# Performance work log

Measured on AMD Instinct MI355X. Metric: run time of the kernel, lower is better.

Reference implementation:

```python
import jax
import jax.numpy as jnp
from jax import lax
import numpy as np

D_MODEL = 1024
BATCH = 4
SEQ = 4096
DEPTH = 4

SSM_WIDTH = D_MODEL // 2
SSM_GROUP = 16
SSM_GROUPS = SSM_WIDTH // SSM_GROUP
SSM_STATE = 64
DT_MIN = 1e-3
DT_MAX = 1e-1
CONV_CH = D_MODEL // 2
CONV_K = 3
HEAD_DIM = 64
N_HEADS = (D_MODEL // 2) // HEAD_DIM
N_KV_HEADS = 2
GQA = N_HEADS // N_KV_HEADS
ATTN_WIDTH = N_HEADS * HEAD_DIM
KV_WIDTH = N_KV_HEADS * HEAD_DIM
CMP_BLOCK = 32
SEL_BLOCK = 64
N_SELECT = 16
WINDOW = 512
CMP_HIDDEN = 256
Q_CHUNK = 64
FORCE_SCORE = 1e4
NSA_BRANCHES = 3
MIX_BRANCHES = 3
D_FF = -(-8 * D_MODEL // (3 * 256)) * 256
RMS_EPS = 1e-6
IN_WIDTH = SSM_WIDTH + 3 * CONV_CH + ATTN_WIDTH + 6 * KV_WIDTH + N_HEADS * NSA_BRANCHES + MIX_BRANCHES * D_MODEL


def rms_norm(x, g):
    xf = x.astype(jnp.float32)
    y = xf * lax.rsqrt(jnp.mean(xf * xf, axis=-1, keepdims=True) + RMS_EPS)
    return (y * g.astype(jnp.float32)).astype(x.dtype)


def masked_softmax(s, mask):
    s = jnp.where(mask, s, -jnp.inf)
    m = jnp.max(s, axis=-1, keepdims=True)
    m = jnp.where(jnp.isfinite(m), m, 0.0)
    e = jnp.exp(s - m)
    return e / jnp.maximum(jnp.sum(e, axis=-1, keepdims=True), 1e-30)


def split_projection(z):
    sizes = ([SSM_WIDTH, CONV_CH, CONV_CH, CONV_CH, ATTN_WIDTH] + [KV_WIDTH] * 6
             + [N_HEADS * NSA_BRANCHES, MIX_BRANCHES * D_MODEL])
    return jnp.split(z, np.cumsum(sizes)[:-1].tolist(), axis=-1)


def s5_mixer(u, lam_re, lam_im, b_re, b_im, c_re, c_im, d_skip, log_dt, w_glu):
    bsz, seq, _ = u.shape
    f32 = jnp.float32
    uf = u.astype(f32).reshape(bsz, seq, SSM_GROUPS, SSM_GROUP)
    lam = lax.complex(lam_re.astype(f32), lam_im.astype(f32))
    dt = jnp.exp(log_dt.astype(f32))[:, None]
    lam_bar = jnp.exp(lam * dt)
    b = lax.complex(b_re.astype(f32), b_im.astype(f32))
    b_bar = ((lam_bar - 1.0) / lam)[..., None] * b
    c = lax.complex(c_re.astype(f32), c_im.astype(f32))
    bu = jnp.einsum('bsgh,gph->bsgp', uf.astype(jnp.complex64), b_bar)
    a = jnp.broadcast_to(lam_bar, bu.shape)

    def combine(left, right):
        a_l, b_l = left
        a_r, b_r = right
        return a_r * a_l, a_r * b_l + b_r

    _, states = lax.associative_scan(combine, (a, bu), axis=1)
    y = jnp.einsum('bsgp,ghp->bsgh', states, c).real + d_skip.astype(f32).reshape(SSM_GROUPS, SSM_GROUP) * uf
    y = jax.nn.gelu(y.reshape(bsz, seq, SSM_WIDTH)).astype(u.dtype)
    y_lin, y_gate = jnp.split(y @ w_glu, 2, axis=-1)
    return y_lin * jax.nn.sigmoid(y_gate)


def short_conv_mixer(xin, gate_b, gate_c, conv_w, w_out):
    z = gate_c * xin
    z = lax.conv_general_dilated(z, conv_w[:, None, :], window_strides=(1,), padding=[(CONV_K - 1, 0)],
                                 dimension_numbers=('NWC', 'WIO', 'NWC'), feature_group_count=CONV_CH)
    return (gate_b * z) @ w_out


def nsa_mixer(q, k_cmp, v_cmp, k_sel, v_sel, k_win, v_win, gate_logits,
              q_norm_g, k_norm_g, cmp_pe, cmp_w1, cmp_w2, w_o):
    bsz, seq, _ = q.shape
    f32 = jnp.float32
    scale = HEAD_DIM ** -0.5
    pos = jnp.arange(seq)

    def heads(t, n):
        return t.reshape(bsz, seq, n, HEAD_DIM)

    q = rms_norm(heads(q, N_HEADS), q_norm_g).reshape(bsz, seq, N_KV_HEADS, GQA, HEAD_DIM)

    n_cmp = seq // CMP_BLOCK

    def compress(t, which):
        blocks = heads(t, N_KV_HEADS).reshape(bsz, n_cmp, CMP_BLOCK, N_KV_HEADS, HEAD_DIM) + cmp_pe[which][:, None, :]
        blocks = blocks.transpose(0, 1, 3, 2, 4).reshape(bsz, n_cmp, N_KV_HEADS, CMP_BLOCK * HEAD_DIM)
        return jax.nn.gelu(blocks @ cmp_w1[which]) @ cmp_w2[which]

    kc = rms_norm(compress(k_cmp, 0), k_norm_g[0])
    vc = compress(v_cmp, 1)
    s = jnp.einsum('bqhgd,bchd->bhgqc', q, kc).astype(f32) * scale
    cmp_end = (jnp.arange(n_cmp) + 1) * CMP_BLOCK - 1
    p_cmp = masked_softmax(s, cmp_end[None, :] <= pos[:, None])
    o_cmp = jnp.einsum('bhgqc,bchd->bqhgd', p_cmp.astype(vc.dtype), vc)

    n_blocks = seq // SEL_BLOCK
    n_top = min(N_SELECT, n_blocks)
    imp = jnp.sum(p_cmp, axis=2).reshape(bsz, N_KV_HEADS, seq, n_blocks, SEL_BLOCK // CMP_BLOCK).sum(-1)
    blk = jnp.arange(n_blocks)[None, :]
    cur = (pos // SEL_BLOCK)[:, None]
    forced = (blk == 0) | (blk == cur) | (blk == cur - 1)
    visible = blk * SEL_BLOCK <= pos[:, None]
    imp = jnp.where(forced, FORCE_SCORE, jnp.where(visible, imp, -jnp.inf))
    _, sel_idx = lax.top_k(imp, n_top)

    ks_blocks = rms_norm(heads(k_sel, N_KV_HEADS), k_norm_g[1]).reshape(
        bsz, n_blocks, SEL_BLOCK, N_KV_HEADS, HEAD_DIM).transpose(0, 3, 1, 2, 4)
    vs_blocks = heads(v_sel, N_KV_HEADS).reshape(
        bsz, n_blocks, SEL_BLOCK, N_KV_HEADS, HEAD_DIM).transpose(0, 3, 1, 2, 4)
    pad = ((0, 0), (WINDOW, 0), (0, 0), (0, 0))
    kw_pad = jnp.pad(rms_norm(heads(k_win, N_KV_HEADS), k_norm_g[2]), pad)
    vw_pad = jnp.pad(heads(v_win, N_KV_HEADS), pad)
    b_ix = jnp.arange(bsz)[:, None, None, None]
    h_ix = jnp.arange(N_KV_HEADS)[None, :, None, None]
    n_sel_keys = n_top * SEL_BLOCK

    def query_chunk(c):
        start = c * Q_CHUNK
        t = start + jnp.arange(Q_CHUNK)
        qc = lax.dynamic_slice_in_dim(q, start, Q_CHUNK, axis=1)
        idx = lax.dynamic_slice_in_dim(sel_idx, start, Q_CHUNK, axis=2)
        kg = ks_blocks[b_ix, h_ix, idx].reshape(bsz, N_KV_HEADS, Q_CHUNK, n_sel_keys, HEAD_DIM)
        vg = vs_blocks[b_ix, h_ix, idx].reshape(bsz, N_KV_HEADS, Q_CHUNK, n_sel_keys, HEAD_DIM)
        key_pos = (idx[..., None] * SEL_BLOCK + jnp.arange(SEL_BLOCK)).reshape(bsz, N_KV_HEADS, Q_CHUNK, n_sel_keys)
        s_sel = jnp.einsum('bqhgd,bhqkd->bhgqk', qc, kg).astype(f32) * scale
        p_sel = masked_softmax(s_sel, (key_pos <= t[:, None])[:, :, None])
        o_sel = jnp.einsum('bhgqk,bhqkd->bqhgd', p_sel.astype(vg.dtype), vg)
        kwc = lax.dynamic_slice_in_dim(kw_pad, start, Q_CHUNK + WINDOW, axis=1)
        vwc = lax.dynamic_slice_in_dim(vw_pad, start, Q_CHUNK + WINDOW, axis=1)
        wpos = (start - WINDOW + jnp.arange(Q_CHUNK + WINDOW))[None, :]
        wmask = (wpos <= t[:, None]) & (wpos > t[:, None] - WINDOW) & (wpos >= 0)
        s_win = jnp.einsum('bqhgd,bkhd->bhgqk', qc, kwc).astype(f32) * scale
        p_win = masked_softmax(s_win, wmask)
        o_win = jnp.einsum('bhgqk,bkhd->bqhgd', p_win.astype(vwc.dtype), vwc)
        return o_sel, o_win

    o_sel, o_win = lax.map(query_chunk, jnp.arange(seq // Q_CHUNK))

    def unchunk(o):
        return jnp.moveaxis(o, 0, 1).reshape(bsz, seq, N_KV_HEADS, GQA, HEAD_DIM)

    g = jax.nn.sigmoid(gate_logits.astype(f32)).reshape(bsz, seq, N_KV_HEADS, GQA, NSA_BRANCHES).astype(q.dtype)
    o = g[..., 0:1] * o_cmp + g[..., 1:2] * unchunk(o_sel) + g[..., 2:3] * unchunk(o_win)
    return o.reshape(bsz, seq, ATTN_WIDTH) @ w_o


def setup_inputs(seed: int = 0) -> dict:
    key = jax.random.key(seed)
    ks = jax.random.split(key, 24)
    f32 = jnp.float32
    nl, G, P, H = DEPTH, SSM_GROUPS, SSM_STATE, SSM_GROUP

    def nrm(k, shape, scale):
        return scale * jax.random.normal(k, shape, f32)

    return {
        'x': nrm(ks[0], (BATCH, SEQ, D_MODEL), 1.0),
        'mix_norm_g': 1.0 + nrm(ks[1], (nl, D_MODEL), 0.02),
        'w_in': nrm(ks[2], (nl, D_MODEL, IN_WIDTH), D_MODEL ** -0.5),
        'ssm_lam_re': -0.5 + nrm(ks[3], (nl, G, P), 0.01),
        'ssm_lam_im': jnp.pi * jnp.arange(P, dtype=f32) + nrm(ks[4], (nl, G, P), 0.01),
        'ssm_b_re': nrm(ks[5], (nl, G, P, H), (2 * H) ** -0.5),
        'ssm_b_im': nrm(ks[6], (nl, G, P, H), (2 * H) ** -0.5),
        'ssm_c_re': nrm(ks[7], (nl, G, H, P), 0.5 ** 0.5),
        'ssm_c_im': nrm(ks[8], (nl, G, H, P), 0.5 ** 0.5),
        'ssm_d': nrm(ks[9], (nl, SSM_WIDTH), 1.0),
        'ssm_log_dt': jax.random.uniform(ks[10], (nl, G), f32, float(np.log(DT_MIN)), float(np.log(DT_MAX))),
        'ssm_w_glu': nrm(ks[11], (nl, SSM_WIDTH, 2 * D_MODEL), SSM_WIDTH ** -0.5),
        'conv_w': nrm(ks[12], (nl, CONV_K, CONV_CH), CONV_K ** -0.5),
        'conv_w_out': nrm(ks[13], (nl, CONV_CH, D_MODEL), CONV_CH ** -0.5),
        'q_norm_g': 1.0 + nrm(ks[14], (nl, HEAD_DIM), 0.02),
        'k_norm_g': 1.0 + nrm(ks[15], (nl, NSA_BRANCHES, HEAD_DIM), 0.02),
        'cmp_pe': nrm(ks[16], (nl, 2, CMP_BLOCK, HEAD_DIM), 0.1),
        'cmp_w1': nrm(ks[17], (nl, 2, CMP_BLOCK * HEAD_DIM, CMP_HIDDEN), (CMP_BLOCK * HEAD_DIM) ** -0.5),
        'cmp_w2': nrm(ks[18], (nl, 2, CMP_HIDDEN, HEAD_DIM), CMP_HIDDEN ** -0.5),
        'nsa_w_o': nrm(ks[19], (nl, ATTN_WIDTH, D_MODEL), ATTN_WIDTH ** -0.5),
        'w_out': nrm(ks[20], (nl, D_MODEL, D_MODEL), D_MODEL ** -0.5),
        'ffn_norm_g': 1.0 + nrm(ks[21], (nl, D_MODEL), 0.02),
        'ffn_w_gate_up': nrm(ks[22], (nl, D_MODEL, 2 * D_FF), D_MODEL ** -0.5),
        'ffn_w_down': nrm(ks[23], (nl, D_FF, D_MODEL), D_FF ** -0.5),
    }


def reference(x, mix_norm_g, w_in, ssm_lam_re, ssm_lam_im, ssm_b_re, ssm_b_im, ssm_c_re, ssm_c_im,
              ssm_d, ssm_log_dt, ssm_w_glu, conv_w, conv_w_out, q_norm_g, k_norm_g, cmp_pe, cmp_w1,
              cmp_w2, nsa_w_o, w_out, ffn_norm_g, ffn_w_gate_up, ffn_w_down):
    bsz, seq, _ = x.shape
    for i in range(DEPTH):
        h = rms_norm(x, mix_norm_g[i])
        (u, c_b, c_c, c_x, q, k_c, v_c, k_s, v_s, k_w, v_w, nsa_gates, mix_gates) = split_projection(h @ w_in[i])
        y_ssm = s5_mixer(u, ssm_lam_re[i], ssm_lam_im[i], ssm_b_re[i], ssm_b_im[i], ssm_c_re[i], ssm_c_im[i],
                         ssm_d[i], ssm_log_dt[i], ssm_w_glu[i])
        y_conv = short_conv_mixer(c_x, c_b, c_c, conv_w[i], conv_w_out[i])
        y_attn = nsa_mixer(q, k_c, v_c, k_s, v_s, k_w, v_w, nsa_gates, q_norm_g[i], k_norm_g[i],
                           cmp_pe[i], cmp_w1[i], cmp_w2[i], nsa_w_o[i])
        gates = jax.nn.sigmoid(mix_gates.astype(jnp.float32)).astype(x.dtype).reshape(bsz, seq, MIX_BRANCHES, D_MODEL)
        mixed = gates[:, :, 0] * y_ssm + gates[:, :, 1] * y_conv + gates[:, :, 2] * y_attn
        x = x + mixed @ w_out[i]
        h = rms_norm(x, ffn_norm_g[i])
        f_gate, f_up = jnp.split(h @ ffn_w_gate_up[i], 2, axis=-1)
        x = x + (jax.nn.silu(f_gate) * f_up) @ ffn_w_down[i]
    return x
```

## Files before the change

kernel.hip:

```cpp
#include <hip/hip_runtime.h>
#include <hip/hip_cooperative_groups.h>
#include <stdint.h>
#include <cstdio>
#include <cstring>
namespace cg = cooperative_groups;

#ifndef MEGA
#define MEGA 1
#endif

typedef unsigned short bf16_t;
typedef short bf16x8 __attribute__((ext_vector_type(8)));
typedef float f32x4 __attribute__((ext_vector_type(4)));

#define T_TOK 16384
#define SEQL 4096
#define DM 1024
#define ZLD 6528
#define NIN 6424
#define DFF 2816
#define DEPTH 4
#define LDH 1088
#define LD5 576
#define LDA 2880
// ... 41 lines not shown
__device__ void conv_job(const float* __restrict__ src, int K, int Nsrc, int col0, int ncols, bf16_t* __restrict__ dst, int drow0, float* lt, int b0, int bs, int mode = 0) {
  const int tid = TIDX;
  const int kt = K >> 6, nt = (ncols + 63) >> 6;
  for (int tile = b0; tile < kt * nt; tile += bs) {
    const int tk = tile % kt, tn = tile / kt;
    const int nl = tid & 63, kl = tid >> 6;
    const int n = tn * 64 + nl;
#pragma unroll
    for (int i = 0; i < 16; ++i) {
      const int k = kl + 4 * i;
      int sc = col0 + n;
      if (mode == 1) { const int t = n >> 7, r = n & 127, wc = r >> 6, nn = (r & 63) >> 4, ii = r & 15; sc = ((nn < 2) ? 0 : DFF) + t * 64 + wc * 32 + (nn & 1) * 16 + ii; }
      float v = (n < ncols) ? src[(size_t)(tk * 64 + k) * Nsrc + sc] : 0.f;
      lt[nl * 65 + k] = v;
    }
    __syncthreads();
    const int k8 = (tid & 7) * 8, n2 = tid >> 3;
#pragma unroll
    for (int i = 0; i < 2; ++i) {
      const int nn = n2 + 32 * i;
      if (tn * 64 + nn < ncols) {
        const float* r = lt + nn * 65 + k8;
        uint4 w;
        w.x = pack2(r[0], r[1]); w.y = pack2(r[2], r[3]); w.z = pack2(r[4], r[5]); w.w = pack2(r[6], r[7]);
        *(uint4*)(dst + (size_t)(drow0 + tn * 64 + nn) * (K + 64) + tk * 64 + k8) = w;
      }
    }
    __syncthreads();
  }
}

__device__ void phase_convert(const Params& P, int layer, char* smem) {
  float* lt = (float*)smem;
  const int b0 = BIDX, bs = gridDim.x;
  const float* w_in = P.in[2] + (size_t)layer * DM * NIN;
  conv_job(w_in, DM, NIN, 0, 3328, P.Wt_in, 0, lt, b0, bs);
  conv_job(w_in, DM, NIN, 3352, 3072, P.Wt_in, ZC_MIX, lt, b0, bs);
  conv_job(w_in, DM, NIN, 3328, 24, P.Wt_in, ZC_NG, lt, b0, bs);
  conv_job(P.in[17] + (size_t)(layer * 2 + 0) * 2048 * 256, 2048, 256, 0, 256, P.Wt_c1, 0, lt, b0, bs);
  conv_job(P.in[17] + (size_t)(layer * 2 + 1) * 2048 * 256, 2048, 256, 0, 256, P.Wt_c1, 256, lt, b0, bs);
}
__device__ void phase_convert_late(const Params& P, int layer, char* smem, int b0, int bs) {
  float* lt = (float*)smem;
  conv_job(P.in[11] + (size_t)layer * 512 * 2048, 512, 2048, 0, 2048, P.Wt_glu, 0, lt, b0, bs);
  conv_job(P.in[13] + (size_t)layer * 512 * 1024, 512, 1024, 0, 1024, P.Wt_conv, 0, lt, b0, bs);
  conv_job(P.in[19] + (size_t)layer * 512 * 1024, 512, 1024, 0, 1024, P.Wt_o, 0, lt, b0, bs);
  conv_job(P.in[20] + (size_t)layer * 1024 * 1024, 1024, 1024, 0, 1024, P.Wt_out, 0, lt, b0, bs);
  conv_job(P.in[22] + (size_t)layer * 1024 * 5632, 1024, 5632, 0, 5632, P.Wt_gu, 0, lt, b0, bs, 1);
  conv_job(P.in[23] + (size_t)layer * DFF * 1024, DFF, 1024, 0, 1024, P.Wt_down, 0, lt, b0, bs);
}

__device__ void phase_rmsnorm(const float* __restrict__ xin, float* __restrict__ xcopy, const float* __restrict__ g, bf16_t* __restrict__ out) {
  const int lane = TIDX & 63, wave = TIDX >> 6;
  for (int tok = BIDX * 4 + wave; tok < T_TOK; tok += gridDim.x * 4) {
    const float4* xr = (const float4*)(xin + (size_t)tok * DM);
    float4 v[4];
    float ss = 0.f;
#pragma unroll
    for (int i = 0; i < 4; ++i) { v[i] = xr[lane + 64 * i]; ss += v[i].x * v[i].x + v[i].y * v[i].y + v[i].z * v[i].z + v[i].w * v[i].w; }
#pragma unroll
    for (int o = 32; o >= 1; o >>= 1) ss += __shfl_xor(ss, o);
    const float r = rsqrtf(ss * (1.0f / DM) + RMS_EPS);
    if (xcopy) {
      float4* xc = (float4*)(xcopy + (size_t)tok * DM);
#pragma unroll
      for (int i = 0; i < 4; ++i) xc[lane + 64 * i] = v[i];
    }
#pragma unroll
    for (int i = 0; i < 4; ++i) {
      const float4 gg = ((const float4*)g)[lane + 64 * i];
      uint2 w; w.x = pack2(v[i].x * r * gg.x, v[i].y * r * gg.y); w.y = pack2(v[i].z * r * gg.z, v[i].w * r * gg.w);
      *(uint2*)(out + (size_t)tok * LDH + (lane + 64 * i) * 4) = w;
    }
  }
}

template <bool A_GATHER = false>
__device__ __forceinline__ void gemm_main(const bf16_t* __restrict__ A, size_t lda, const bf16_t* __restrict__ Bt, int ldb, int K, f32x4 (&acc)[4][4], char* smem, size_t kstepA = 64) {
  const int tid = TIDX, lane = tid & 63, wave = tid >> 6, wr = wave >> 1, wc = wave & 1, l15 = lane & 15, q4 = lane >> 4;
  const int lrow = tid >> 3, lch = tid & 7;
  const bf16_t* ap = A_GATHER ? A : A + (size_t)lrow * lda + lch * 8;
  const bf16_t* bp = Bt + (size_t)lrow * ldb + lch * 8;
  const size_t sa = A_GATHER ? lda : (size_t)32 * lda, sb = (size_t)32 * ldb;
  typedef unsigned u32x4 __attribute__((ext_vector_type(4)));
  u32x4 ra0, ra1, ra2, ra3, rb0, rb1, rb2, rb3;
  u32x4 rc0, rc1, rc2, rc3, rd0, rd1, rd2, rd3;
  int nk = K >> 6;
  asm volatile("" : "+s"(nk));
  const int st_off = lds_off(lrow, lch);
  const int sw = (l15 >> 1) & 7;
  const int fr0 = l15 * 128 + (((q4 ^ (sw & 3)) << 4) | ((sw >> 2) << 6));
  const int a_off = wr * 8192 + fr0, b_off = 16384 + wc * 8192 + fr0;
#ifndef EXP_GL
#define EXP_GL 0
#endif
#ifndef EXP_LDSW
#define EXP_LDSW 0
#endif
#if EXP_GL
#define GLQ const volatile u32x4*
#define GLREP 2
#else
#define GLQ const u32x4*
#define GLREP 1
#endif
#if EXP_LDSW == 1
// ... 71 lines not shown
#define GLOAD(AP, BP) do { ra0 = *(const uint4*)(AP); ra1 = *(const uint4*)((AP) + sa); ra2 = *(const uint4*)((AP) + 2 * sa); ra3 = *(const uint4*)((AP) + 3 * sa); \
                           rb0 = *(const uint4*)(BP); rb1 = *(const uint4*)((BP) + sb); rb2 = *(const uint4*)((BP) + 2 * sb); rb3 = *(const uint4*)((BP) + 3 * sb); } while (0)
#define LSTORE(PS) do { *(uint4*)(PS) = ra0; *(uint4*)((PS) + 4096) = ra1; *(uint4*)((PS) + 8192) = ra2; *(uint4*)((PS) + 12288) = ra3; \
                        *(uint4*)((PS) + 16384) = rb0; *(uint4*)((PS) + 20480) = rb1; *(uint4*)((PS) + 24576) = rb2; *(uint4*)((PS) + 28672) = rb3; } while (0)
  GLOAD(ap, bp);
  LSTORE(smem + st_off);
  __syncthreads();
#pragma nounroll
  for (int kt = 0; kt < nk; ++kt) {
    const int bo = (kt & 1) * 32768;
    const bool more = kt + 1 < nk;
    if (more) { const bf16_t* ap2 = ap + (kt + 1) * 64; const bf16_t* bp2 = bp + (kt + 1) * 64; GLOAD(ap2, bp2); }
#pragma unroll
    for (int ks = 0; ks < 2; ++ks) {
      bf16x8 af[4], bfr[4];
      const char* pa = smem + bo + (a_off ^ (ks * 64));
      const char* pb = smem + bo + (b_off ^ (ks * 64));
#pragma unroll
      for (int m = 0; m < 4; ++m) af[m] = *(const bf16x8*)(pa + m * 2048);
#pragma unroll
      for (int n = 0; n < 4; ++n) bfr[n] = *(const bf16x8*)(pb + n * 2048);
#pragma unroll
      for (int m = 0; m < 4; ++m)
#pragma unroll
        for (int n = 0; n < 4; ++n) acc[m][n] = __builtin_amdgcn_mfma_f32_16x16x32_bf16(bfr[n], af[m], acc[m][n], 0, 0, 0);
    }
    if (more) { char* ps = smem + (bo ^ 32768) + st_off; LSTORE(ps); }
    __syncthreads();
  }
#undef GLOAD
#undef LSTORE
}

__device__ __forceinline__ void zero_acc(f32x4 (&acc)[4][4]) {
#pragma unroll
  for (int m = 0; m < 4; ++m)
#pragma unroll
    for (int n = 0; n < 4; ++n) acc[m][n] = (f32x4){0.f, 0.f, 0.f, 0.f};
}
__device__ __forceinline__ bool tile_coords(int u, int nN, int& tm, int& tn) {
  const int nfull = nN >> 3, full = nfull * 1024, xcd = u & 7;
  if (u < full) {
    const int loc = u >> 3, sb = loc >> 6, mi = loc & 7, ni = (loc >> 3) & 7;
    tm = xcd * 16 + (sb & 1) * 8 + mi; tn = (sb >> 1) * 8 + ni;
    return true;
  }
  const int loc = (u - full) >> 3;
  tm = xcd * 16 + (loc & 15); tn = nfull * 8 + (loc >> 4);
  return (loc >> 4) < (nN & 7);
}
__device__ __forceinline__ int tile_slots(int nN) { return 1024 * (nN >> 3) + ((nN & 7) ? 512 : 0); }
#define EPI_SETUP const int lane_ = TIDX & 63, wave_ = TIDX >> 6; const int rbase = tm * 128 + (wave_ >> 1) * 64 + (lane_ & 15); const int cbase = tn * 128 + (wave_ & 1) * 64 + (lane_ >> 4) * 4;

__device__ void phase_gemm_in(const Params& P, char* smem) {
  for (int u = BIDX; u < tile_slots(51); u += gridDim.x) {
    int tm, tn; if (!tile_coords(u, 51, tm, tn)) continue;
    f32x4 acc[4][4]; zero_acc(acc);
    gemm_main(P.hbuf + (size_t)tm * 128 * LDH, LDH, P.Wt_in + (size_t)tn * 128 * LDH, LDH, DM, acc, smem);
    EPI_SETUP
    const bool is_gate = (tn >= ZC_MIX / 128) && (tn < ZC_NG / 128);
#pragma unroll
    for (int m = 0; m < 4; ++m)
#pragma unroll
      for (int n = 0; n < 4; ++n) {
        const int row = rbase + m * 16, col = cbase + n * 16;
        f32x4 v = acc[m][n];
        if (is_gate) { v[0] = sigmoidf_(v[0]); v[1] = sigmoidf_(v[1]); v[2] = sigmoidf_(v[2]); v[3] = sigmoidf_(v[3]); }
        uint2 w; w.x = pack2(v[0], v[1]); w.y = pack2(v[2], v[3]);
        *(uint2*)(smem + (row - tm * 128) * 272 + (col - tn * 128) * 2) = w;
      }
    __syncthreads();
    {
      const int tid = TIDX;
#pragma unroll
      for (int i = 0; i < 8; ++i) {
        const int id = tid + 256 * i, r = id >> 4, c16 = id & 15;
        const uint4 v = *(const uint4*)(smem + r * 272 + c16 * 16);
        *(uint4*)(P.z + (size_t)(tm * 128 + r) * ZLD + tn * 128 + c16 * 8) = v;
      }
    }
    __syncthreads();
  }
}
__device__ void phase_gemm_resid(const Params& P, const bf16_t* A, int lda, const bf16_t* Bt, int K, char* smem, float alpha = 1.0f) {
  for (int u = BIDX; u < tile_slots(8); u += gridDim.x) {
    int tm, tn; if (!tile_coords(u, 8, tm, tn)) continue;
    f32x4 acc[4][4]; zero_acc(acc);
    gemm_main(A + (size_t)tm * 128 * lda, lda, Bt + (size_t)tn * 128 * (K + 64), K + 64, K, acc, smem);
    EPI_SETUP
#pragma unroll
    for (int m = 0; m < 4; ++m)
#pragma unroll
      for (int n = 0; n < 4; ++n) {
        const int row = rbase + m * 16, col = cbase + n * 16;
        float4* p = (float4*)(P.x + (size_t)row * DM + col);
        float4 v = *p;
        v.x += alpha * acc[m][n][0]; v.y += alpha * acc[m][n][1]; v.z += alpha * acc[m][n][2]; v.w += alpha * acc[m][n][3];
        *p = v;
      }
  }
}
__device__ void phase_gemm_gateup(const Params& P, char* smem) {
  bf16_t* act = P.z;
  for (int u = BIDX; u < tile_slots(44); u += gridDim.x) {
    int tm, tn; if (!tile_coords(u, 44, tm, tn)) continue;
    f32x4 acc[4][4]; zero_acc(acc);
    gemm_main(P.hbuf + (size_t)tm * 128 * LDH, LDH, P.Wt_gu + (size_t)tn * 128 * LDH, LDH, DM, acc, smem);
    const int lane_ = TIDX & 63, wave_ = TIDX >> 6;
    const int rbase = tm * 128 + (wave_ >> 1) * 64 + (lane_ & 15);
    const int cbase = tn * 64 + (wave_ & 1) * 32 + (lane_ >> 4) * 4;
#pragma unroll
    for (int m = 0; m < 4; ++m)
#pragma unroll
      for (int n = 0; n < 2; ++n) {
        const int row = rbase + m * 16, col = cbase + n * 16;
        float o[4];
#pragma unroll
        for (int r = 0; r < 4; ++r) { const float gq = acc[m][n][r]; o[r] = gq * sigmoidf_(gq) * acc[m][n + 2][r]; }
        uint2 w; w.x = pack2(o[0], o[1]); w.y = pack2(o[2], o[3]);
        *(uint2*)(smem + (row - tm * 128) * 144 + (col - tn * 64) * 2) = w;
      }
    __syncthreads();
    {
      const int tid = TIDX;
#pragma unroll
      for (int i = 0; i < 4; ++i) {
// ... 205 lines not shown
      const float2 ev = send[qq * 64 + p];
      const float tr = l16r * cur_r - l16i * cur_i + ev.x, ti = l16r * cur_i + l16i * cur_r + ev.y;
      cur_r = tr; cur_i = ti;
    }
    car_r = cur_r; car_i = cur_i;
    float cpr = lbr * mine_r - lbi * mine_i, cpi = lbr * mine_i + lbi * mine_r;
#pragma unroll
    for (int i = 0; i < 16; ++i) {
      *(uint32_t*)(stb + (q * 16 + i) * 136 + 2 * p) = pack2(locr[i] + cpr, loci[i] + cpi);
      const float tr = lbr * cpr - lbi * cpi, ti = lbr * cpi + lbi * cpr;
      cpr = tr; cpi = ti;
    }
    __syncthreads();
    {
      f32x4 acc = (f32x4){0.f, 0.f, 0.f, 0.f};
#pragma unroll
      for (int ks = 0; ks < 4; ++ks) {
        const bf16x8 as = *(const bf16x8*)(stb + (w * 16 + l15) * 136 + ks * 32 + q4 * 8);
        acc = __builtin_amdgcn_mfma_f32_16x16x32_bf16(as, cB[ks], acc, 0, 0, 0);
      }
#pragma unroll
      for (int r = 0; r < 4; ++r) {
        const size_t t = tok0 + w * 16 + q4 * 4 + r;
        const float uval = bf2f(usb[(chunk & 1) * 1024 + (w * 16 + q4 * 4 + r) * 16 + l15]);
        const float y = gelu_tanh(acc[r] + dk * uval);
        P.ys[t * LD5 + g * 16 + l15] = (bf16_t)(pack2(y, 0.f) & 0xffffu);
      }
    }
  }
}

__device__ __forceinline__ void load8(const bf16_t* p, float (&f)[8]) {
  const uint4 w = *(const uint4*)p;
  f[0] = lo2f(w.x); f[1] = hi2f(w.x); f[2] = lo2f(w.y); f[3] = hi2f(w.y); f[4] = lo2f(w.z); f[5] = hi2f(w.z); f[6] = lo2f(w.w); f[7] = hi2f(w.w);
}
__device__ __forceinline__ void store8(bf16_t* p, const float (&f)[8]) {
  uint4 w; w.x = pack2(f[0], f[1]); w.y = pack2(f[2], f[3]); w.z = pack2(f[4], f[5]); w.w = pack2(f[6], f[7]);
  *(uint4*)p = w;
}
__device__ void prep_unit(const Params& P, int layer, int ck, char* smem) {
  const int tid = TIDX;
  const int tok0 = ck * 64, b = tok0 >> 12, s0 = tok0 & 4095;
  const bf16_t* z = P.z;
  {
    const float* cw = P.in[12] + (size_t)layer * 3 * 512;
    const int c2 = tid * 2;
    const float w00 = cw[c2], w01 = cw[c2 + 1], w10 = cw[512 + c2], w11 = cw[512 + c2 + 1], w20 = cw[1024 + c2], w21 = cw[1024 + c2 + 1];
    float p2a = 0.f, p2b = 0.f, p1a = 0.f, p1b = 0.f;
    if (s0 >= 2) {
      const uint32_t cc2 = *(const uint32_t*)(z + (size_t)(tok0 - 2) * ZLD + ZC_CC + c2), cx2 = *(const uint32_t*)(z + (size_t)(tok0 - 2) * ZLD + ZC_CX + c2);
      const uint32_t cc1 = *(const uint32_t*)(z + (size_t)(tok0 - 1) * ZLD + ZC_CC + c2), cx1 = *(const uint32_t*)(z + (size_t)(tok0 - 1) * ZLD + ZC_CX + c2);
      p2a = lo2f(cc2) * lo2f(cx2); p2b = hi2f(cc2) * hi2f(cx2); p1a = lo2f(cc1) * lo2f(cx1); p1b = hi2f(cc1) * hi2f(cx1);
    }
#pragma unroll 4
    for (int t = 0; t < 64; ++t) {
      const size_t ro = (size_t)(tok0 + t) * ZLD;
      const uint32_t cb = *(const uint32_t*)(z + ro + ZC_CB + c2), cc = *(const uint32_t*)(z + ro + ZC_CC + c2), cx = *(const uint32_t*)(z + ro + ZC_CX + c2);
      const float p0a = lo2f(cc) * lo2f(cx), p0b = hi2f(cc) * hi2f(cx);
      const float oa = lo2f(cb) * (w00 * p2a + w10 * p1a + w20 * p0a), ob_ = hi2f(cb) * (w01 * p2b + w11 * p1b + w21 * p0b);
      *(uint32_t*)(P.cv + (size_t)(tok0 + t) * LD5 + c2) = pack2(oa, ob_);
      p2a = p1a; p2b = p1b; p1a = p0a; p1b = p0b;
    }
  }
  {
    const float* qg = P.in[14] + (size_t)layer * 64;
    const int d8 = (tid & 7) * 8;
    float gq[8];
#pragma unroll
    for (int j = 0; j < 8; ++j) gq[j] = qg[d8 + j] * (0.125f * 1.44269504089f);
#pragma unroll 2
    for (int it = 0; it < 16; ++it) {
      const int row = it * 32 + (tid >> 3), t = row >> 3, h = row & 7;
      float f[8]; load8(z + (size_t)(tok0 + t) * ZLD + ZC_Q + h * 64 + d8, f);
      float ss = 0.f;
#pragma unroll
      for (int j = 0; j < 8; ++j) ss += f[j] * f[j];
      ss += __shfl_xor(ss, 1); ss += __shfl_xor(ss, 2); ss += __shfl_xor(ss, 4);
      const float r = rsqrtf(ss * (1.0f / 64.f) + RMS_EPS);
#pragma unroll
      for (int j = 0; j < 8; ++j) f[j] = f[j] * r * gq[j];
      store8(P.qn + (size_t)(tok0 + t) * 512 + h * 64 + d8, f);
    }
  }
  {
    const float* kg = P.in[15] + (size_t)layer * 3 * 64;
    const int d8 = (tid & 7) * 8;
#pragma unroll 2
    for (int it = 0; it < 8; ++it) {
      const int row = it * 32 + (tid >> 3), which = row >> 7, t = (row >> 1) & 63, kvh = row & 1;
      float f[8]; load8(z + (size_t)(tok0 + t) * ZLD + (which ? ZC_KW : ZC_KS) + kvh * 64 + d8, f);
      float ss = 0.f;
#pragma unroll
      for (int j = 0; j < 8; ++j) ss += f[j] * f[j];
      ss += __shfl_xor(ss, 1); ss += __shfl_xor(ss, 2); ss += __shfl_xor(ss, 4);
      const float r = rsqrtf(ss * (1.0f / 64.f) + RMS_EPS);
#pragma unroll
      for (int j = 0; j < 8; ++j) f[j] = f[j] * r * kg[(1 + which) * 64 + d8 + j];
      bf16_t* dst = (which ? P.kwn : P.ksn) + ((size_t)(b * 2 + kvh) * SEQL + s0 + t) * 64 + d8;
      store8(dst, f);
    }
  }
  {
    bf16_t* lt = (bf16_t*)smem;
    for (int which = 0; which < 2; ++which) {
      __syncthreads();
      {
        const int c8 = (tid & 15) * 8;
#pragma unroll
        for (int it = 0; it < 4; ++it) {
          const int t = it * 16 + (tid >> 4);
          const uint4 w = *(const uint4*)(z + (size_t)(tok0 + t) * ZLD + (which ? ZC_VW : ZC_VS) + c8);
          uint32_t* d = (uint32_t*)(lt + t * 130 + c8);
          d[0] = w.x; d[1] = w.y; d[2] = w.z; d[3] = w.w;
        }
      }
      __syncthreads();
      const int lane = tid & 63, wave = tid >> 6;
      bf16_t* dstb = which ? P.vwT : P.vsT;
#pragma unroll 4
      for (int it = 0; it < 32; ++it) {
        const int row = it * 4 + wave;
        dstb[((size_t)(b * 2) * 64 + row) * LDV + s0 + lane] = lt[lane * 130 + row];
      }
    }
  }
}
__device__ void phase_prep(const Params& P, int layer, char* smem) {
  const int bid = BIDX;
  if (bid < 128) { phase_gemm_cmp1(P, smem, bid, 128); __syncthreads(); phase_convert_late(P, layer, smem, 128 + bid, 256); }
  else if (bid < 384) { prep_unit(P, layer, bid - 128, smem); }
  else phase_convert_late(P, layer, smem, bid - 384, 256);
}

__device__ void phase_cmp2(const Params& P, int layer, char* smem) {
  const int lane = TIDX & 63, wave = TIDX >> 6;
  const float* hidp = (const float*)P.acmp;
  float* hs = (float*)(smem + wave * 1024);
  for (int wu = BIDX * 4 + wave; wu < 2048; wu += gridDim.x * 4) {
    const int which = wu >> 10, row = wu & 1023;
    const float* w2 = P.in[18] + (size_t)(layer * 2 + which) * 256 * 64;
#pragma unroll
    for (int i = 0; i < 4; ++i) {
      const int k = lane + 64 * i;
      float sv = P.cbias[which * 256 + k];
#pragma unroll
      for (int kq = 0; kq < 4; ++kq) sv += hidp[((size_t)(kq * 2 + which) * 1024 + row) * 256 + k];
      hs[k] = gelu_tanh(sv);
    }
    float acc = 0.f;
#pragma unroll 8
    for (int k = 0; k < 256; ++k) acc += hs[k] * w2[k * 64 + lane];
    const int kvh = row & 1, bc = row >> 1, b = bc >> 7, c = bc & 127;
    if (which == 0) {
      float ss = acc * acc;
#pragma unroll
      for (int o = 32; o >= 1; o >>= 1) ss += __shfl_xor(ss, o);
      const float r = rsqrtf(ss * (1.0f / 64.f) + RMS_EPS);
      const float v = acc * r * P.in[15][(size_t)layer * 3 * 64 + lane];
      P.kc[((size_t)(b * 2 + kvh) * 128 + c) * 64 + lane] = (bf16_t)(pack2(v, 0.f) & 0xffff);
    } else {
      P.vcT[((size_t)(b * 2 + kvh) * 64 + lane) * 128 + c] = (bf16_t)(pack2(acc, 0.f) & 0xffff);
    }
  }
}

#define NEGBIG (-1e30f)
#define NQ 2
__device__ __forceinline__ void attn_load_tiles(const bf16_t* __restrict__ Kp, const bf16_t* __restrict__ Vp, int vstride, char* KT, char* VT) {
  const int tid = TIDX;
  const int row = tid >> 3, ch = tid & 7;
  const int so = lds_off(row, ch);
  const uint4 k0 = *(const uint4*)(Kp + (size_t)row * 64 + ch * 8), k1 = *(const uint4*)(Kp + (size_t)(row + 32) * 64 + ch * 8);
  const uint4 v0 = *(const uint4*)(Vp + (size_t)row * vstride + ch * 8), v1 = *(const uint4*)(Vp + (size_t)(row + 32) * vstride + ch * 8);
  *(uint4*)(KT + so) = k0; *(uint4*)(KT + so + 4096) = k1;
  *(uint4*)(VT + so) = v0; *(uint4*)(VT + so + 4096) = v1;
}
#define KV_ISSUE(Kp, Vp, vstride) do { const int tid_ = TIDX; const int row_ = tid_ >> 3, ch_ = tid_ & 7; \
    rk0 = *(const uint4*)((Kp) + (size_t)row_ * 64 + ch_ * 8); rk1 = *(const uint4*)((Kp) + (size_t)(row_ + 32) * 64 + ch_ * 8); \
    rv0 = *(const uint4*)((Vp) + (size_t)row_ * (vstride) + ch_ * 8); rv1 = *(const uint4*)((Vp) + (size_t)(row_ + 32) * (vstride) + ch_ * 8); } while (0)
#define KV_STORE() do { const int tid_ = TIDX; const int so_ = lds_off(tid_ >> 3, tid_ & 7); \
    *(uint4*)(KT + so_) = rk0; *(uint4*)(KT + so_ + 4096) = rk1; *(uint4*)(VT + so_) = rv0; *(uint4*)(VT + so_ + 4096) = rv1; } while (0)
__device__ __forceinline__ void attn_scores(const char* KT, int kfr0, const bf16x8 (&qf)[NQ][2], f32x4 (&S)[4][NQ]) {
#pragma unroll
  for (int mk = 0; mk < 4; ++mk)
// ... 251 lines not shown
    __syncthreads();
    KV_STORE();
    int jn = (j < c) ? j + 1 : j;
    KV_ISSUE(kb + (size_t)jn * 64 * 64, vb + jn * 64, LDV);
    __syncthreads();
    int pb = 0;
    for (;;) {
      const char* KTc = smem + pb * 32768; const char* VTc = KTc + 8192;
      __builtin_amdgcn_sched_barrier(0);
      attn_scores(KTc, kfr0, qf, S);
      if (j == c) attn_mask(S, 1, 3, hb, posbase, 0, l15, q4);
      else if (j == c - 8) attn_mask(S, 2, 3, hb, posbase, 0, l15, q4);
      attn_softmax_step(S, m, l, O, true);
      attn_pv(VTc, vfr0, S, O);
      if (j == c) break;
      { char* KT = smem + (pb ^ 1) * 32768; char* VT = KT + 8192; KV_STORE(); }
      j = jn; jn = (j < c) ? j + 1 : j;
      KV_ISSUE(kb + (size_t)jn * 64 * 64, vb + jn * 64, LDV);
      __syncthreads();
      pb ^= 1;
    }
  }
#pragma unroll
  for (int nq = 0; nq < NQ; ++nq) {
    float lt = l[nq]; lt += __shfl_xor(lt, 16); lt += __shfl_xor(lt, 32);
    const float sc = sigmoidf_(bf2f(P.z[(tok0 + nq * 16 + l15) * ZLD + ZC_NG + h * 3 + 2])) / fmaxf(lt, 1e-30f);
#pragma unroll
    for (int md = 0; md < 4; ++md) {
      const uint2 ov = oreg[md][nq];
      uint2 w; w.x = pack2(lo2f(ov.x) + O[md][nq][0] * sc, hi2f(ov.x) + O[md][nq][1] * sc); w.y = pack2(lo2f(ov.y) + O[md][nq][2] * sc, hi2f(ov.y) + O[md][nq][3] * sc);
      *(uint2*)(P.ob + (tok0 + nq * 16 + l15) * LD5 + h * 64 + md * 16 + q4 * 4) = w;
    }
  }
}
__device__ void phase_attn_s5(const Params& P, int layer, char* smem, int pass) {
  if (BIDX < 128) { s5_unit(P, layer, BIDX, smem); }
  unsigned* ctr = P.bar + 3600 + (layer * 2 + pass) * 56;
  volatile int* slot = (volatile int*)(smem + 65024);
  for (;;) {
    __syncthreads();
    if (threadIdx.x == 0) *slot = (int)atomicAdd(ctr, 1u);
    __syncthreads();
    const int u = __builtin_amdgcn_readfirstlane(*slot);
    if (u >= 1024) break;
    attn_unit(P, u, smem);
  }
}

#define NPHASE 11
__device__ __forceinline__ void run_phase(const Params& P, int layer, int ph, char* smem, float alpha = 1.0f) {
  switch (ph) {
    case 0: phase_convert(P, layer, smem); phase_cmp_bias(P, layer);
            phase_rmsnorm(layer == 0 ? P.in[0] : P.x, layer == 0 ? P.x : nullptr, P.in[1] + (size_t)layer * DM, P.hbuf); break;
    case 1: phase_gemm_in(P, smem); break;
    case 2: phase_prep(P, layer, smem); break;
    case 3: break;
    case 4: phase_cmp2(P, layer, smem); break;
    case 5: phase_attn_s5(P, layer, smem, alpha == 0.0f ? 1 : 0); break;
    case 6: phase_merge(P, smem); break;
    case 7: phase_gemm_resid(P, P.hbuf, LDH, P.Wt_out, DM, smem, alpha); break;
    case 8: phase_rmsnorm(P.x, nullptr, P.in[21] + (size_t)layer * DM, P.hbuf); break;
    case 9: phase_gemm_gateup(P, smem); break;
    case 10: phase_gemm_resid(P, P.z, LDA, P.Wt_down, DFF, smem, alpha); break;
  }
}

#ifndef REPEAT_MASK
#define REPEAT_MASK 0
#endif
#if !MEGA
__global__ void __launch_bounds__(256, 2) k_phase(Params P, int layer, int ph) {
  __shared__ __attribute__((aligned(16))) char smem[65536];
  run_phase(P, layer, ph, smem);
}
#else
#define XB_TMO      128
#define XB_XCNT(j)  (256  + 64 * (j))
#define XB_XSUB(j)  (1280 + 64 * (j))
#define XB_XGEN(j)  (2304 + 64 * (j))
#define XB_TOP      3328
#define XB_TOPGEN   3392
#define XCD_BAR_WORDS 3456
#define XB_SPIN_CAP (1u << 22)
__device__ __forceinline__ unsigned xb_ld(unsigned* p)              { return __hip_atomic_load(p, __ATOMIC_RELAXED, __HIP_MEMORY_SCOPE_AGENT); }
__device__ __forceinline__ unsigned xb_add(unsigned* p, unsigned v) { return __hip_atomic_fetch_add(p, v, __ATOMIC_RELAXED, __HIP_MEMORY_SCOPE_AGENT); }
__device__ __forceinline__ unsigned xb_xcc_id() { return (unsigned)__builtin_amdgcn_s_getreg((3 << 11) | 20) & 0xFu; }
#define XB_SPIN(cond, bar) do { unsigned _sp = 0; while (cond) { __builtin_amdgcn_s_sleep(1); \
    if ((++_sp & 255u) == 0u) { if (xb_ld(&(bar)[XB_TMO])) break; if (_sp > XB_SPIN_CAP) { atomicAdd(&(bar)[XB_TMO], 1u); break; } } } } while (0)
struct XcdBarrier { unsigned* bar; unsigned x, nloc, nx; };
__device__ __forceinline__ void xcd_barrier_complete(unsigned* bar, unsigned x, unsigned& nloc, unsigned& nx) {
  const unsigned G = gridDim.x;
  unsigned sum, cnt, mine, sp = 0u;
  for (;;) {
    sum = 0u; cnt = 0u; mine = 0u;
#pragma unroll
    for (unsigned j = 0; j < 16; ++j) { const unsigned c = xb_ld(&bar[XB_XCNT(j)]); sum += c; cnt += (c > 0u) ? 1u : 0u; mine = (j == x) ? c : mine; }
    if (sum == G) break;
    __builtin_amdgcn_s_sleep(1);
    if ((++sp & 255u) == 0u) { if (xb_ld(&bar[XB_TMO])) break; if (sp > XB_SPIN_CAP) { atomicAdd(&bar[XB_TMO], 1u); break; } }
  }
  nloc = mine > 0u ? mine : 1u; nx = cnt > 0u ? cnt : 1u;
}
__device__ __forceinline__ void xcd_barrier(const XcdBarrier& b) {
  asm volatile("s_waitcnt vmcnt(0)" ::: "memory");
  __syncthreads();
  if (threadIdx.x == 0) {
    unsigned* bar = b.bar;
// ... 95 lines not shown
```

Baseline: 5.645 ms.

## Fuse QK RMS-norm and V transpose into input GEMM epilogue

Moves the per-head RMS-norm of q/k and the transposition of the value projections out of the prep phase and into the epilogue of the input-projection GEMM. The epilogue works from the tile already staged in shared memory, so those columns are no longer written to z and read back. The prep phase keeps only the short conv, and its freed blocks now share the late weight-conversion work. The fused epilogue holds 64 floats per thread, which adds register pressure and makes tiles uneven. The change also adjusts unroll pragmas in the rmsnorm and conv loops.

After: 5.516 ms. 2.3% less time.

```diff
diff --git a/kernel.hip b/kernel.hip
--- a/kernel.hip
+++ b/kernel.hip
@@ -117,6 +117,7 @@
 
 __device__ void phase_rmsnorm(const float* __restrict__ xin, float* __restrict__ xcopy, const float* __restrict__ g, bf16_t* __restrict__ out) {
   const int lane = TIDX & 63, wave = TIDX >> 6;
+#pragma unroll 2
   for (int tok = BIDX * 4 + wave; tok < T_TOK; tok += gridDim.x * 4) {
     const float4* xr = (const float4*)(xin + (size_t)tok * DM);
     float4 v[4];
@@ -294,7 +295,7 @@
 __device__ __forceinline__ int tile_slots(int nN) { return 1024 * (nN >> 3) + ((nN & 7) ? 512 : 0); }
 #define EPI_SETUP const int lane_ = TIDX & 63, wave_ = TIDX >> 6; const int rbase = tm * 128 + (wave_ >> 1) * 64 + (lane_ & 15); const int cbase = tn * 128 + (wave_ & 1) * 64 + (lane_ >> 4) * 4;
 
-__device__ void phase_gemm_in(const Params& P, char* smem) {
+__device__ void phase_gemm_in(const Params& P, int layer, char* smem) {
   for (int u = BIDX; u < tile_slots(51); u += gridDim.x) {
     int tm, tn; if (!tile_coords(u, 51, tm, tn)) continue;
     f32x4 acc[4][4]; zero_acc(acc);
@@ -312,8 +313,50 @@
         *(uint2*)(smem + (row - tm * 128) * 272 + (col - tn * 128) * 2) = w;
       }
     __syncthreads();
-    {
-      const int tid = TIDX;
+    const int tid = TIDX;
+    const bool t_q = (tn >= ZC_Q / 128) && (tn < ZC_KC / 128), t_ks = (tn == ZC_KS / 128), t_kw = (tn == ZC_KW / 128);
+    const bool t_vs = (tn == ZC_VS / 128), t_vw = (tn == ZC_VW / 128);
+    if (t_q || t_ks || t_kw) {
+      const int r = tid >> 1, hh = tid & 1;
+      const float* gp = t_q ? (P.in[14] + (size_t)layer * 64) : (P.in[15] + (size_t)layer * 3 * 64 + (t_ks ? 64 : 128));
+      const float gs = t_q ? (0.125f * 1.44269504089f) : 1.0f;
+      float f[64];
+      float ss = 0.f;
+#pragma unroll
+      for (int j = 0; j < 8; ++j) {
+        const uint4 w = *(const uint4*)(smem + r * 272 + hh * 128 + j * 16);
+        f[j * 8 + 0] = lo2f(w.x); f[j * 8 + 1] = hi2f(w.x); f[j * 8 + 2] = lo2f(w.y); f[j * 8 + 3] = hi2f(w.y);
+        f[j * 8 + 4] = lo2f(w.z); f[j * 8 + 5] = hi2f(w.z); f[j * 8 + 6] = lo2f(w.w); f[j * 8 + 7] = hi2f(w.w);
+      }
+#pragma unroll
+      for (int j = 0; j < 64; ++j) ss += f[j] * f[j];
+      const float rn = rsqrtf(ss * (1.0f / 64.f) + RMS_EPS) * gs;
+      const int tok = tm * 128 + r;
+      bf16_t* dst;
+      if (t_q) dst = P.qn + (size_t)tok * 512 + ((tn - ZC_Q / 128) * 2 + hh) * 64;
+      else dst = (t_ks ? P.ksn : P.kwn) + ((size_t)((tok >> 12) * 2 + hh) * SEQL + (tok & 4095)) * 64;
+#pragma unroll
+      for (int j = 0; j < 8; ++j) {
+        uint4 w;
+        w.x = pack2(f[j * 8 + 0] * rn * gp[j * 8 + 0], f[j * 8 + 1] * rn * gp[j * 8 + 1]); w.y = pack2(f[j * 8 + 2] * rn * gp[j * 8 + 2], f[j * 8 + 3] * rn * gp[j * 8 + 3]);
+        w.z = pack2(f[j * 8 + 4] * rn * gp[j * 8 + 4], f[j * 8 + 5] * rn * gp[j * 8 + 5]); w.w = pack2(f[j * 8 + 6] * rn * gp[j * 8 + 6], f[j * 8 + 7] * rn * gp[j * 8 + 7]);
+        *(uint4*)(dst + j * 8) = w;
+      }
+    } else if (t_vs || t_vw) {
+      const int col = tid >> 1, hh = tid & 1;
+      const int tok0 = tm * 128 + hh * 64;
+      bf16_t* dst = (t_vs ? P.vsT : P.vwT) + ((size_t)((tok0 >> 12) * 2) * 64 + col) * LDV + (tok0 & 4095);
+#pragma unroll
+      for (int j = 0; j < 8; ++j) {
+        unsigned short e[8];
+#pragma unroll
+        for (int i = 0; i < 8; ++i) e[i] = *(const unsigned short*)(smem + (hh * 64 + j * 8 + i) * 272 + col * 2);
+        uint4 w;
+        w.x = (unsigned)e[0] | ((unsigned)e[1] << 16); w.y = (unsigned)e[2] | ((unsigned)e[3] << 16);
+        w.z = (unsigned)e[4] | ((unsigned)e[5] << 16); w.w = (unsigned)e[6] | ((unsigned)e[7] << 16);
+        *(uint4*)(dst + j * 8) = w;
+      }
+    } else {
 #pragma unroll
       for (int i = 0; i < 8; ++i) {
         const int id = tid + 256 * i, r = id >> 4, c16 = id & 15;
@@ -625,7 +668,7 @@
       const uint32_t cc1 = *(const uint32_t*)(z + (size_t)(tok0 - 1) * ZLD + ZC_CC + c2), cx1 = *(const uint32_t*)(z + (size_t)(tok0 - 1) * ZLD + ZC_CX + c2);
       p2a = lo2f(cc2) * lo2f(cx2); p2b = hi2f(cc2) * hi2f(cx2); p1a = lo2f(cc1) * lo2f(cx1); p1b = hi2f(cc1) * hi2f(cx1);
     }
-#pragma unroll 4
+#pragma unroll 8
     for (int t = 0; t < 64; ++t) {
       const size_t ro = (size_t)(tok0 + t) * ZLD;
       const uint32_t cb = *(const uint32_t*)(z + ro + ZC_CB + c2), cc = *(const uint32_t*)(z + ro + ZC_CC + c2), cx = *(const uint32_t*)(z + ro + ZC_CX + c2);
@@ -635,74 +678,12 @@
       p2a = p1a; p2b = p1b; p1a = p0a; p1b = p0b;
     }
   }
-  {
-    const float* qg = P.in[14] + (size_t)layer * 64;
-    const int d8 = (tid & 7) * 8;
-    float gq[8];
-#pragma unroll
-    for (int j = 0; j < 8; ++j) gq[j] = qg[d8 + j] * (0.125f * 1.44269504089f);
-#pragma unroll 2
-    for (int it = 0; it < 16; ++it) {
-      const int row = it * 32 + (tid >> 3), t = row >> 3, h = row & 7;
-      float f[8]; load8(z + (size_t)(tok0 + t) * ZLD + ZC_Q + h * 64 + d8, f);
-      float ss = 0.f;
-#pragma unroll
-      for (int j = 0; j < 8; ++j) ss += f[j] * f[j];
-      ss += __shfl_xor(ss, 1); ss += __shfl_xor(ss, 2); ss += __shfl_xor(ss, 4);
-      const float r = rsqrtf(ss * (1.0f / 64.f) + RMS_EPS);
-#pragma unroll
-      for (int j = 0; j < 8; ++j) f[j] = f[j] * r * gq[j];
-      store8(P.qn + (size_t)(tok0 + t) * 512 + h * 64 + d8, f);
-    }
-  }
-  {
-    const float* kg = P.in[15] + (size_t)layer * 3 * 64;
-    const int d8 = (tid & 7) * 8;
-#pragma unroll 2
-    for (int it = 0; it < 8; ++it) {
-      const int row = it * 32 + (tid >> 3), which = row >> 7, t = (row >> 1) & 63, kvh = row & 1;
-      float f[8]; load8(z + (size_t)(tok0 + t) * ZLD + (which ? ZC_KW : ZC_KS) + kvh * 64 + d8, f);
-      float ss = 0.f;
-#pragma unroll
-      for (int j = 0; j < 8; ++j) ss += f[j] * f[j];
-      ss += __shfl_xor(ss, 1); ss += __shfl_xor(ss, 2); ss += __shfl_xor(ss, 4);
-      const float r = rsqrtf(ss * (1.0f / 64.f) + RMS_EPS);
-#pragma unroll
-      for (int j = 0; j < 8; ++j) f[j] = f[j] * r * kg[(1 + which) * 64 + d8 + j];
-      bf16_t* dst = (which ? P.kwn : P.ksn) + ((size_t)(b * 2 + kvh) * SEQL + s0 + t) * 64 + d8;
-      store8(dst, f);
-    }
-  }
-  {
-    bf16_t* lt = (bf16_t*)smem;
-    for (int which = 0; which < 2; ++which) {
-      __syncthreads();
-      {
-        const int c8 = (tid & 15) * 8;
-#pragma unroll
-        for (int it = 0; it < 4; ++it) {
-          const int t = it * 16 + (tid >> 4);
-          const uint4 w = *(const uint4*)(z + (size_t)(tok0 + t) * ZLD + (which ? ZC_VW : ZC_VS) + c8);
-          uint32_t* d = (uint32_t*)(lt + t * 130 + c8);
-          d[0] = w.x; d[1] = w.y; d[2] = w.z; d[3] = w.w;
-        }
-      }
-      __syncthreads();
-      const int lane = tid & 63, wave = tid >> 6;
-      bf16_t* dstb = which ? P.vwT : P.vsT;
-#pragma unroll 4
-      for (int it = 0; it < 32; ++it) {
-        const int row = it * 4 + wave;
-        dstb[((size_t)(b * 2) * 64 + row) * LDV + s0 + lane] = lt[lane * 130 + row];
-      }
-    }
-  }
 }
 __device__ void phase_prep(const Params& P, int layer, char* smem) {
   const int bid = BIDX;
-  if (bid < 128) { phase_gemm_cmp1(P, smem, bid, 128); __syncthreads(); phase_convert_late(P, layer, smem, 128 + bid, 256); }
-  else if (bid < 384) { prep_unit(P, layer, bid - 128, smem); }
-  else phase_convert_late(P, layer, smem, bid - 384, 256);
+  if (bid < 128) { phase_gemm_cmp1(P, smem, bid, 128); __syncthreads(); phase_convert_late(P, layer, smem, 128 + bid, 512); }
+  else if (bid < 384) { prep_unit(P, layer, bid - 128, smem); __syncthreads(); phase_convert_late(P, layer, smem, 128 + bid, 512); }
+  else phase_convert_late(P, layer, smem, bid - 384, 512);
 }
 
 __device__ void phase_cmp2(const Params& P, int layer, char* smem) {
@@ -1060,7 +1041,7 @@
   switch (ph) {
     case 0: phase_convert(P, layer, smem); phase_cmp_bias(P, layer);
             phase_rmsnorm(layer == 0 ? P.in[0] : P.x, layer == 0 ? P.x : nullptr, P.in[1] + (size_t)layer * DM, P.hbuf); break;
-    case 1: phase_gemm_in(P, smem); break;
+    case 1: phase_gemm_in(P, layer, smem); break;
     case 2: phase_prep(P, layer, smem); break;
     case 3: break;
     case 4: phase_cmp2(P, layer, smem); break;
```
